# Optimization experiments

Hardware: AMD Instinct MI355X
Metric: run time of the kernel (lower is better)

Reference implementation:

```python
"""One inference step of a hybrid chunk-causal streaming encoder trunk (DEPTH layers).

Each layer is a single mixer sub-layer with parallel head groups (Hymba style):
  h = RMSNorm_pre(x) * (1 + scale(c)) + shift(c)          (adaLN modulation)
  one combined input projection h @ w_in -> columns partitioned into
     stick-breaking group : q, k, v (8 heads x 64) and a SiLU gate (512)
     MLA group            : c_q (384), c_kv (256), shared rotary key (32), SiLU gate (512)
  stick-breaking attention (strictly per-frame causal, no positional encoding)
  multi-head latent attention (block-causal chunk mask, CHUNK = 64, decoupled rotary key)
  branch outputs * SiLU(gate), concatenated -> one output projection w_out
  y = x + gate(c) * RMSNorm_post(out)                   (sandwich norm, adaLN gate)

Inputs:
  x_prompt (BATCH, SEQ, D_MODEL), x_sample (DEC_BATCH, DEC_SEQ, D_MODEL)
  cache_sb_k, cache_sb_v   (DEPTH, DEC_BATCH, PAST_LEN, SB_HEADS, SB_HEAD_DIM)
  cache_mla_ckv            (DEPTH, DEC_BATCH, PAST_LEN, KV_LORA_RANK)   normalised latent
  cache_mla_krope          (DEPTH, DEC_BATCH, PAST_LEN, MLA_ROPE_DIM)   rotated shared key
  c_prompt (BATCH, D_MODEL), c_sample (DEC_BATCH, D_MODEL)
  weights, each with a leading DEPTH axis.
Output tuple:
  (y_prompt (BATCH, SEQ, D_MODEL),
   y_sample (DEC_BATCH, DEC_SEQ, D_MODEL),
   new_sb_k_prompt   (DEPTH, BATCH, SEQ, SB_HEADS, SB_HEAD_DIM),
   new_sb_v_prompt   (DEPTH, BATCH, SEQ, SB_HEADS, SB_HEAD_DIM),
   new_ckv_prompt    (DEPTH, BATCH, SEQ, KV_LORA_RANK),
   new_krope_prompt  (DEPTH, BATCH, SEQ, MLA_ROPE_DIM),
   new_sb_k_sample   (DEPTH, DEC_BATCH, DEC_SEQ, SB_HEADS, SB_HEAD_DIM),
   new_sb_v_sample   (DEPTH, DEC_BATCH, DEC_SEQ, SB_HEADS, SB_HEAD_DIM),
   new_ckv_sample    (DEPTH, DEC_BATCH, DEC_SEQ, KV_LORA_RANK),
   new_krope_sample  (DEPTH, DEC_BATCH, DEC_SEQ, MLA_ROPE_DIM))
"""
import jax, jax.numpy as jnp
from jax import lax

D_MODEL = 1024
BATCH = 32
SEQ = 2048
DEPTH = 1
DEC_BATCH = 16
DEC_SEQ = 64
PAST_LEN = 4096

CHUNK = 64
Q_BLOCK = 128
D_MIX = D_MODEL
SB_WIDTH = D_MIX // 2
MLA_WIDTH = D_MIX - SB_WIDTH
SB_HEAD_DIM = 64
SB_HEADS = SB_WIDTH // SB_HEAD_DIM
MLA_V_DIM = 64
MLA_HEADS = MLA_WIDTH // MLA_V_DIM
MLA_NOPE_DIM = 64
MLA_ROPE_DIM = 32
Q_LORA_RANK = 3 * D_MODEL // 8
KV_LORA_RANK = D_MODEL // 4
ROPE_THETA = 10000.0
EPS = 1e-6
IN_SIZES = (SB_WIDTH, SB_WIDTH, SB_WIDTH, SB_WIDTH,
            Q_LORA_RANK, KV_LORA_RANK, MLA_ROPE_DIM, MLA_WIDTH)
IN_COLS = SB_WIDTH * 4 + Q_LORA_RANK + KV_LORA_RANK + MLA_ROPE_DIM + MLA_WIDTH


def rms_norm(x, g):
    xf = x.astype(jnp.float32)
    y = xf * lax.rsqrt(jnp.mean(xf * xf, axis=-1, keepdims=True) + EPS)
    return (y * g.astype(jnp.float32)).astype(x.dtype)


def rope(x, pos):
    r = x.shape[-1]
    inv_freq = ROPE_THETA ** (-jnp.arange(0, r, 2, dtype=jnp.float32) / r)
    ang = pos.astype(jnp.float32)[:, None] * inv_freq[None, :]
    cos = jnp.cos(ang)[:, None, :]
    sin = jnp.sin(ang)[:, None, :]
    xf = x.astype(jnp.float32)
    x1, x2 = xf[..., : r // 2], xf[..., r // 2:]
    return jnp.concatenate([x1 * cos - x2 * sin, x2 * cos + x1 * sin], axis=-1).astype(x.dtype)


def split_cols(a, sizes):
    out, start = [], 0
    for s in sizes:
        out.append(a[..., start:start + s])
        start += s
    return out


def stick_breaking_block(q, k, v, q_pos, k_pos):
    z = jnp.einsum('bqhd,bkhd->bhqk', q, k).astype(jnp.float32) * (SB_HEAD_DIM ** -0.5)
    causal = k_pos[None, :] < q_pos[:, None]
    log_beta = jax.nn.log_sigmoid(z)
    log_rem = jnp.where(causal, log_beta - z, 0.0)
    tail = lax.cumsum(log_rem, axis=3, reverse=True) - log_rem
    w = jnp.where(causal, jnp.exp(log_beta + tail), 0.0)
    return jnp.einsum('bhqk,bkhd->bqhd', w.astype(v.dtype), v)


def mla_block(q_nope, q_rope, k_nope, k_rope, v, q_pos, k_pos):
    s = (jnp.einsum('bqhn,bkhn->bhqk', q_nope, k_nope)
         + jnp.einsum('bqhr,bkr->bhqk', q_rope, k_rope)).astype(jnp.float32)
    s = s * ((MLA_NOPE_DIM + MLA_ROPE_DIM) ** -0.5)
    visible = (k_pos[None, :] // CHUNK) <= (q_pos[:, None] // CHUNK)
    s = jnp.where(visible, s, jnp.finfo(jnp.float32).min)
    p = jax.nn.softmax(s, axis=-1)
    return jnp.einsum('bhqk,bkhv->bqhv', p.astype(v.dtype), v)


def sweep_query_blocks(fn, qs, kvs, q_pos, k_pos):
    b, t = qs[0].shape[0], qs[0].shape[1]
    if t <= Q_BLOCK:
        return fn(*qs, *kvs, q_pos, k_pos)
    n = t // Q_BLOCK
    qs_b = tuple(jnp.moveaxis(a.reshape(b, n, Q_BLOCK, *a.shape[2:]), 1, 0) for a in qs)

    def one(args):
        blk, pos = args
        return fn(*blk, *kvs, pos, k_pos)

    out = lax.map(one, (qs_b, q_pos.reshape(n, Q_BLOCK)))
    return jnp.moveaxis(out, 0, 1).reshape(b, t, *out.shape[3:])


def mixer_layer(x, c, pos, past_sb_k, past_sb_v, past_ckv, past_krope,
                ada_w, ada_b, pre_g, w_in, q_norm_g, w_uq, kv_norm_g, w_ukv, w_out, post_g):
    b, t, _ = x.shape
    mod = jax.nn.silu(c) @ ada_w + ada_b
    shift, scale, gate = jnp.split(mod[:, None, :], 3, axis=-1)
    h = rms_norm(x, pre_g) * (1.0 + scale) + shift
    proj = h @ w_in
    sb_q, sb_k, sb_v, sb_g, c_q, c_kv, k_rope, mla_g = split_cols(proj, IN_SIZES)
    sb_q = sb_q.reshape(b, t, SB_HEADS, SB_HEAD_DIM)
    sb_k = sb_k.reshape(b, t, SB_HEADS, SB_HEAD_DIM)
    sb_v = sb_v.reshape(b, t, SB_HEADS, SB_HEAD_DIM)
    q = (rms_norm(c_q, q_norm_g) @ w_uq).reshape(b, t, MLA_HEADS, MLA_NOPE_DIM + MLA_ROPE_DIM)
    q_nope = q[..., :MLA_NOPE_DIM]
    q_rope = rope(q[..., MLA_NOPE_DIM:], pos)
    c_kv = rms_norm(c_kv, kv_norm_g)
    k_rope = rope(k_rope[:, :, None, :], pos)[:, :, 0, :]
    if past_sb_k is None:
        all_sb_k, all_sb_v, all_ckv, all_krope, k_pos = sb_k, sb_v, c_kv, k_rope, pos
    else:
        past_len = past_sb_k.shape[1]
        all_sb_k = jnp.concatenate([past_sb_k, sb_k], axis=1)
        all_sb_v = jnp.concatenate([past_sb_v, sb_v], axis=1)
        all_ckv = jnp.concatenate([past_ckv, c_kv], axis=1)
        all_krope = jnp.concatenate([past_krope, k_rope], axis=1)
        k_pos = jnp.concatenate([jnp.arange(past_len, dtype=jnp.int32), pos])
    tk = all_ckv.shape[1]
    kv = (all_ckv @ w_ukv).reshape(b, tk, MLA_HEADS, MLA_NOPE_DIM + MLA_V_DIM)
    k_nope, mla_v = kv[..., :MLA_NOPE_DIM], kv[..., MLA_NOPE_DIM:]
    sb_o = sweep_query_blocks(stick_breaking_block, (sb_q,), (all_sb_k, all_sb_v), pos, k_pos)
    mla_o = sweep_query_blocks(mla_block, (q_nope, q_rope), (k_nope, all_krope, mla_v), pos, k_pos)
    mixed = jnp.concatenate([sb_o.reshape(b, t, SB_WIDTH) * jax.nn.silu(sb_g),
                             mla_o.reshape(b, t, MLA_WIDTH) * jax.nn.silu(mla_g)], axis=-1)
    y = x + gate * rms_norm(mixed @ w_out, post_g)
    return y, sb_k, sb_v, c_kv, k_rope


def setup_inputs(seed: int = 0) -> dict:
    key = jax.random.key(seed)
    ks = jax.random.split(key, 20)
    f32 = jnp.float32
    nrm = lambda k, shape, s=1.0: (jax.random.normal(k, shape, f32) * s)
    return {
        "x_prompt": nrm(ks[0], (BATCH, SEQ, D_MODEL)),
        "x_sample": nrm(ks[1], (DEC_BATCH, DEC_SEQ, D_MODEL)),
        "cache_sb_k": nrm(ks[2], (DEPTH, DEC_BATCH, PAST_LEN, SB_HEADS, SB_HEAD_DIM)),
        "cache_sb_v": nrm(ks[3], (DEPTH, DEC_BATCH, PAST_LEN, SB_HEADS, SB_HEAD_DIM)),
        "cache_mla_ckv": nrm(ks[4], (DEPTH, DEC_BATCH, PAST_LEN, KV_LORA_RANK)),
        "cache_mla_krope": nrm(ks[5], (DEPTH, DEC_BATCH, PAST_LEN, MLA_ROPE_DIM)),
        "c_prompt": nrm(ks[6], (BATCH, D_MODEL)),
        "c_sample": nrm(ks[7], (DEC_BATCH, D_MODEL)),
        "ada_w": nrm(ks[8], (DEPTH, D_MODEL, 3 * D_MODEL), D_MODEL ** -0.5),
        "ada_b": nrm(ks[9], (DEPTH, 3 * D_MODEL), 0.01),
        "pre_norm_g": 1.0 + nrm(ks[10], (DEPTH, D_MODEL), 0.01),
        "w_in": nrm(ks[11], (DEPTH, D_MODEL, IN_COLS), D_MODEL ** -0.5),
        "q_norm_g": 1.0 + nrm(ks[12], (DEPTH, Q_LORA_RANK), 0.01),
        "w_uq": nrm(ks[13], (DEPTH, Q_LORA_RANK, MLA_HEADS * (MLA_NOPE_DIM + MLA_ROPE_DIM)), Q_LORA_RANK ** -0.5),
        "kv_norm_g": 1.0 + nrm(ks[14], (DEPTH, KV_LORA_RANK), 0.01),
        "w_ukv": nrm(ks[15], (DEPTH, KV_LORA_RANK, MLA_HEADS * (MLA_NOPE_DIM + MLA_V_DIM)), KV_LORA_RANK ** -0.5),
        "w_out": nrm(ks[16], (DEPTH, D_MIX, D_MODEL), D_MIX ** -0.5),
        "post_norm_g": 1.0 + nrm(ks[17], (DEPTH, D_MODEL), 0.01),
    }


def reference(x_prompt, x_sample, cache_sb_k, cache_sb_v, cache_mla_ckv, cache_mla_krope,
              c_prompt, c_sample, ada_w, ada_b, pre_norm_g, w_in, q_norm_g, w_uq,
              kv_norm_g, w_ukv, w_out, post_norm_g):
    pos_p = jnp.arange(x_prompt.shape[1], dtype=jnp.int32)
    pos_s = cache_sb_k.shape[2] + jnp.arange(x_sample.shape[1], dtype=jnp.int32)
    yp, ys = x_prompt, x_sample
    sk_p, sv_p, ckv_p, kr_p = [], [], [], []
    sk_s, sv_s, ckv_s, kr_s = [], [], [], []
    for l in range(DEPTH):
        w = (ada_w[l], ada_b[l], pre_norm_g[l], w_in[l], q_norm_g[l], w_uq[l],
             kv_norm_g[l], w_ukv[l], w_out[l], post_norm_g[l])
        yp, a, b_, c_, d_ = mixer_layer(yp, c_prompt, pos_p, None, None, None, None, *w)
        sk_p.append(a); sv_p.append(b_); ckv_p.append(c_); kr_p.append(d_)
        ys, a, b_, c_, d_ = mixer_layer(ys, c_sample, pos_s, cache_sb_k[l], cache_sb_v[l],
                                        cache_mla_ckv[l], cache_mla_krope[l], *w)
        sk_s.append(a); sv_s.append(b_); ckv_s.append(c_); kr_s.append(d_)
    return (yp, ys,
            jnp.stack(sk_p), jnp.stack(sv_p), jnp.stack(ckv_p), jnp.stack(kr_p),
            jnp.stack(sk_s), jnp.stack(sv_s), jnp.stack(ckv_s), jnp.stack(kr_s))
```

## Files before the change

### kernel.hip

```cpp
#include <hip/hip_runtime.h>
#include <hip/hip_cooperative_groups.h>
#include <cstdio>
namespace cg = cooperative_groups;

#define DI __device__ __forceinline__
typedef unsigned short u16;
typedef short bf16x8 __attribute__((ext_vector_type(8)));
typedef short s16x4 __attribute__((ext_vector_type(4)));
typedef float f32x4 __attribute__((ext_vector_type(4)));
typedef float f32x16 __attribute__((ext_vector_type(16)));
typedef unsigned u32x4 __attribute__((ext_vector_type(4)));
typedef unsigned u32x2 __attribute__((ext_vector_type(2)));

constexpr int T_P = 2048, T_S = 64, PAST = 4096;
constexpr int NTOK_P = 65536, NTOK = 66560;
constexpr int TKS = PAST + T_S;
constexpr int NKV = NTOK_P + 16 * TKS;
constexpr int IN_COLS = 3232, NPAD = 3328;
constexpr float EPS = 1e-6f;
constexpr float LOG2E = 1.4426950408889634f;
constexpr float QS_SB = 0.125f * LOG2E;
constexpr float QS_MLA = 0.10206207261596575f * LOG2E;
constexpr float SB_DONE = 7.5e-37f;

// ... 68 lines not shown
                    bool perm, int gtid, int gstride) {
  const int nk8 = K / 8;
  for (int e = gtid; e < NP * nk8; e += gstride) {
    const int pcol = e % NP, k8 = e / NP;
    const int c = perm ? win_src_col(pcol) : pcol;
    float v[8];
#pragma unroll
    for (int i = 0; i < 8; ++i) {
      float x = (c >= 0) ? W[(size_t)(k8 * 8 + i) * N + c] : 0.f;
      if (kscale) x *= kscale[k8 * 8 + i];
      v[i] = x;
    }
    u32x4 o = {pk2(v[0], v[1]), pk2(v[2], v[3]), pk2(v[4], v[5]), pk2(v[6], v[7])};
    *(u32x4*)(Wt + (size_t)pcol * K + k8 * 8) = o;
  }
}

DI void mod_job(const P& p, int job, float* lds) {
  const int cc = job % 48, bh = job / 48;
  const int tid = threadIdx.x, lane = tid & 63, w = tid >> 6;
  float* mod = (float*)(p.ws + OFF_MOD);
  __syncthreads();
  for (int e = tid; e < 24 * 1024; e += 512) {
    const int bl = e >> 10, k = e & 1023;
    const int b = bh * 24 + bl;
    const float cv = b < 32 ? p.c_prompt[b * 1024 + k] : p.c_sample[(b - 32) * 1024 + k];
    lds[k * 24 + bl] = silu_f(cv);
  }
  __syncthreads();
  float acc[24];
#pragma unroll
  for (int i = 0; i < 24; ++i) acc[i] = 0.f;
  const int col = cc * 64 + lane;
  for (int k = w * 128; k < w * 128 + 128; ++k) {
    const float wv = p.ada_w[(size_t)k * 3072 + col];
    const f32x4* s4 = (const f32x4*)(lds + k * 24);
#pragma unroll
    for (int q = 0; q < 6; ++q) {
      const f32x4 s = s4[q];
      acc[q * 4 + 0] += s.x * wv; acc[q * 4 + 1] += s.y * wv; acc[q * 4 + 2] += s.z * wv; acc[q * 4 + 3] += s.w * wv;
    }
  }
  __syncthreads();
#pragma unroll
  for (int i = 0; i < 24; ++i) lds[(w * 24 + i) * 64 + lane] = acc[i];
  __syncthreads();
  for (int e = tid; e < 24 * 64; e += 512) {
    const int bl = e >> 6, l = e & 63;
    float s = 0.f;
#pragma unroll
    for (int ww = 0; ww < 8; ++ww) s += lds[(ww * 24 + bl) * 64 + l];
    const int b = bh * 24 + bl, c = cc * 64 + l;
    mod[b * 3072 + c] = s + p.ada_b[c];
  }
  __syncthreads();
}

DI void phase0(const P& p, char* smem) {
  const int tid = threadIdx.x;
  const int gtid = blockIdx.x * 512 + tid, gstride = gridDim.x * 512;
  if (gtid == 0) { *(int*)(p.ws + OFF_CTR) = 0; }
  for (int job = blockIdx.x; job < 96; job += gridDim.x) mod_job(p, job, (float*)smem);
  transpose_w(p.w_in, 1024, IN_COLS, NPAD, (u16*)(p.ws + OFF_WIN), nullptr, true, gtid, gstride);
  transpose_w(p.w_uq, 384, 768, 768, (u16*)(p.ws + OFF_WUQ), p.q_norm_g, false, gtid, gstride);
  transpose_w(p.w_ukv, 256, 1024, 1024, (u16*)(p.ws + OFF_WUKV), nullptr, false, gtid, gstride);
  transpose_w(p.w_out, 1024, 1024, 1024, (u16*)(p.ws + OFF_WOUT), nullptr, false, gtid, gstride);
  {
    u16* ckv = (u16*)(p.ws + OFF_CKV);
    for (int e = gtid; e < 16 * PAST * 32; e += gstride) {
      const int c8 = e & 31, s = (e >> 5) & 4095, b = e >> 17;
      const f32x4* src = (const f32x4*)(p.cache_ckv + ((size_t)(b * PAST + s) * 256 + c8 * 8));
      const f32x4 a = src[0], c = src[1];
      u32x4 o = {pk2(a.x, a.y), pk2(a.z, a.w), pk2(c.x, c.y), pk2(c.z, c.w)};
      *(u32x4*)(ckv + ((size_t)(NTOK + b * PAST + s) * 256 + c8 * 8)) = o;
    }
    u16* kr = (u16*)(p.ws + OFF_KROPE);
    for (int e = gtid; e < 16 * PAST * 4; e += gstride) {
      const int c8 = e & 3, s = (e >> 2) & 4095, b = e >> 14;
      const f32x4* src = (const f32x4*)(p.cache_krope + ((size_t)(b * PAST + s) * 32 + c8 * 8));
      const f32x4 a = src[0], c = src[1];
      u32x4 o = {pk2(a.x, a.y), pk2(a.z, a.w), pk2(c.x, c.y), pk2(c.z, c.w)};
      *(u32x4*)(kr + ((size_t)(NTOK + b * PAST + s) * 32 + c8 * 8)) = o;
    }
  }
  {
    float* tab = (float*)(p.ws + OFF_ROPE);
    for (int e = gtid; e < 2112 * 16; e += gstride) {
      const int idx = e >> 4, i = e & 15;
      const int pos = idx < 2048 ? idx : PAST + (idx - 2048);
      const float inv = exp2f(-(float)i * (13.287712379549449f / 16.f));
      const float ang = (float)pos * inv;
      tab[idx * 32 + i] = cosf(ang);
      tab[idx * 32 + 16 + i] = sinf(ang);
    }
  }
}

DI void phase1(const P& p) {
  const int lane = threadIdx.x & 63, gw = blockIdx.x * 8 + (threadIdx.x >> 6), ngw = gridDim.x * 8;
  const float* mod = (const float*)(p.ws + OFF_MOD);
  u16* hb = (u16*)(p.ws + OFF_H);
  for (int row = gw; row < NTOK; row += ngw) {
    const float* xr; int bm;
    if (row < NTOK_P) { xr = p.x_prompt + (size_t)row * 1024; bm = row >> 11; }
    else { xr = p.x_sample + (size_t)(row - NTOK_P) * 1024; bm = 32 + ((row - NTOK_P) >> 6); }
    const f32x4* x4 = (const f32x4*)xr;
    const f32x4* sh4 = (const f32x4*)(mod + bm * 3072);
    const f32x4* sc4 = (const f32x4*)(mod + bm * 3072 + 1024);
    const f32x4* g4 = (const f32x4*)p.pre_g;
    f32x4 v[4]; float ss = 0.f;
#pragma unroll
    for (int j = 0; j < 4; ++j) { v[j] = x4[lane + 64 * j]; ss += v[j].x * v[j].x + v[j].y * v[j].y + v[j].z * v[j].z + v[j].w * v[j].w; }
    ss = wave_sum(ss);
    const float r = rsqrtf(ss * (1.f / 1024.f) + EPS);
#pragma unroll
    for (int j = 0; j < 4; ++j) {
      const int c4 = lane + 64 * j;
      const f32x4 g = g4[c4], sc = sc4[c4], sh = sh4[c4];
      const float o0 = v[j].x * r * g.x * (1.f + sc.x) + sh.x;
      const float o1 = v[j].y * r * g.y * (1.f + sc.y) + sh.y;
      const float o2 = v[j].z * r * g.z * (1.f + sc.z) + sh.z;
      const float o3 = v[j].w * r * g.w * (1.f + sc.w) + sh.w;
      u32x2 o = {pk2(o0, o1), pk2(o2, o3)};
      *(u32x2*)(hb + (size_t)row * 1024 + c4 * 4) = o;
    }
  }
}

#define LAS __attribute__((address_space(3)))
constexpr int BM = 256, BK = 64, HALF = 128, HTB = HALF * BK * 2, NXCD = 8, WGM = 8;
constexpr int XCH_OFF = 131072;
DI int lds_byte(int r, int c) { const int st = (r >> 4) * 2 + (c >> 5), rr = r & 15, cc = c & 31, ob = rr * 64 + cc * 2; return st * 1024 + (ob ^ (((ob >> 9) & 1) << 5)); }
DI void stage_rc(int b, int& R, int& C) { const int st = b / 1024, sb = b % 1024, swz = sb ^ (((sb >> 9) & 1) << 5); R = (st >> 1) * 16 + swz / 64; C = (st & 1) * 32 + (swz % 64) / 2; }
DI int perm32(int rho) { const int n = rho >> 4, i = rho & 15; return 8 * (i >> 2) + 4 * n + (i & 3); }

struct Unit { int pm, pn; };
struct StaticOrder {
  int nM, nN, nwg, G, c;
  DI void init(int M, int N, int G_, int c_) { nM = M / BM; nN = N / BM; nwg = nM * nN; G = G_; c = c_; }
  DI bool next(int i, Unit& u) const {
    const long L = (long)i * G + c; if (L >= nwg) return false;
    int wgid = (int)L; { const int q = nwg / NXCD, r = nwg % NXCD, xcd = wgid % NXCD, off = wgid / NXCD; wgid = (xcd < r ? xcd * (q + 1) : r * (q + 1) + (xcd - r) * q) + off; }
    const int nig = WGM * nN, gid = wgid / nig, fm = gid * WGM, gsz = (nM - fm) < WGM ? (nM - fm) : WGM;
    u.pm = fm + ((wgid % nig) % gsz); u.pn = (wgid % nig) / gsz; return true;
  }
};

typedef f32x4 acc_t[2][2][4][2];
template <class Epi>
DI void gemm_phase(LAS unsigned char* lds, const u16* Ag, const u16* Btg, const int K, const StaticOrder& S, const Epi& E) {
  int tid = threadIdx.x; asm volatile("" : "+v"(tid));
  const int wid = __builtin_amdgcn_readfirstlane(tid >> 6), lane = tid & 63, wr = wid >> 2, wc = wid & 3, fr = lane & 15, fq = lane >> 4;
  const int nt = K / BK;
  unsigned voffA[2], voffB[2];
#pragma unroll
  for (int i = 0; i < 2; ++i) { int R, C; stage_rc(tid * 16 + i * 8192, R, C); const int Rb = Epi::PERM ? ((R & ~31) + perm32(R & 31)) : R;
    voffA[i] = (unsigned)(R * K + C) * 2u; voffB[i] = (unsigned)(Rb * K + C) * 2u; }
// ... 101 lines not shown
  }
  __syncthreads();
#pragma unroll
  for (int ai = 0; ai < 2; ++ai)
#pragma unroll
    for (int m = 0; m < 4; ++m) { const f32x4 t = *(const LAS f32x4*)(xch + (128 * ai + 64 * wr + 16 * m + fr) * 4); ss[ai][m] = (t.x + t.y) + (t.z + t.w); }
}

struct EpiG1 {
  static constexpr bool PERM = true;
  P p; LAS unsigned char* lds;
  DI void operator()(const acc_t& acc, const Unit& u, int, int, int, int) const {
    int t_ = threadIdx.x; asm volatile("" : "+v"(t_));
    const int wid_ = __builtin_amdgcn_readfirstlane(t_ >> 6), wr = wid_ >> 2, wc = wid_ & 3, fr = t_ & 15, fq = (t_ >> 4) & 3;
    char* ws_ = p.ws; float* out_ = p.out; asm volatile("" : "+s"(ws_), "+s"(out_));
    (void)out_;
    const int nt = u.pn;
    const bool samp = u.pm >= 256;
    const int row0 = u.pm * 256 + wr * 64 + fr;
    const int rl0 = samp ? row0 - NTOK_P : row0;
    const int c8 = wc * 32 + 8 * fq;
    if (nt < 2) {
      u16* base = (u16*)(ws_ + OFF_SBQ) + nt * 256 + c8;
#pragma unroll
      for (int ai = 0; ai < 2; ++ai)
#pragma unroll
        for (int m = 0; m < 4; ++m) { u16* rp = base + (size_t)(row0 + ai * 128 + m * 16) * 512;
#pragma unroll
          for (int bj = 0; bj < 2; ++bj) *(u32x4*)(rp + bj * 128) = pack8(acc[ai][bj][m][0] * QS_SB, acc[ai][bj][m][1] * QS_SB); }
    } else if (nt < 6) {
      const bool isv = nt >= 4;
      const int cb = (nt & 1) * 256 + c8;
      float* ofb = out_ + (samp ? (isv ? O_SVS : O_SKS) : (isv ? O_SVP : O_SKP)) + cb;
      u16* base = (u16*)(ws_ + (isv ? OFF_SBV : OFF_SBK)) + cb;
#pragma unroll
      for (int ai = 0; ai < 2; ++ai)
#pragma unroll
        for (int m = 0; m < 4; ++m) { u16* rp = base + (size_t)(row0 + ai * 128 + m * 16) * 512; float* of = ofb + (size_t)(rl0 + ai * 128 + m * 16) * 512;
#pragma unroll
          for (int bj = 0; bj < 2; ++bj) { *(f32x4*)(of + bj * 128) = acc[ai][bj][m][0]; *(f32x4*)(of + bj * 128 + 4) = acc[ai][bj][m][1];
            *(u32x4*)(rp + bj * 128) = pack8(acc[ai][bj][m][0], acc[ai][bj][m][1]); } }
    } else if (nt < 8 || nt >= 11) {
      const int cb = (nt < 8 ? (nt - 6) * 256 : 512 + (nt - 11) * 256) + c8;
      u16* base = (u16*)(ws_ + OFF_GATES) + cb;
#pragma unroll
      for (int ai = 0; ai < 2; ++ai)
#pragma unroll
        for (int m = 0; m < 4; ++m) { u16* rp = base + (size_t)(row0 + ai * 128 + m * 16) * 1024;
#pragma unroll
          for (int bj = 0; bj < 2; ++bj) { f32x4 a = acc[ai][bj][m][0], b = acc[ai][bj][m][1];
            a.x = silu_f(a.x); a.y = silu_f(a.y); a.z = silu_f(a.z); a.w = silu_f(a.w); b.x = silu_f(b.x); b.y = silu_f(b.y); b.z = silu_f(b.z); b.w = silu_f(b.w);
            *(u32x4*)(rp + bj * 128) = pack8(a, b); } }
    } else if (nt == 8 || nt == 9) {
      const int part = nt - 8;
      float ss[2][4];
#pragma unroll
      for (int ai = 0; ai < 2; ++ai)
#pragma unroll
        for (int m = 0; m < 4; ++m) { float s = sq4(acc[ai][0][m][0]) + sq4(acc[ai][0][m][1]); if (part == 0) s += sq4(acc[ai][1][m][0]) + sq4(acc[ai][1][m][1]); ss[ai][m] = s; }
      rowsum_xch(ss, (LAS float*)(lds + XCH_OFF), wr, wc, fr, fq);
      float* cqss = (float*)(ws_ + OFF_CQSS) + (size_t)part * NTOK;
      if (wc == 0 && fq == 0) {
#pragma unroll
        for (int ai = 0; ai < 2; ++ai)
#pragma unroll
          for (int m = 0; m < 4; ++m) cqss[row0 + ai * 128 + m * 16] = ss[ai][m];
      }
      u16* base = (u16*)(ws_ + OFF_CQ) + part * 256 + c8;
#pragma unroll
      for (int ai = 0; ai < 2; ++ai)
#pragma unroll
        for (int m = 0; m < 4; ++m) { u16* rp = base + (size_t)(row0 + ai * 128 + m * 16) * 384;
          *(u32x4*)(rp) = pack8(acc[ai][0][m][0], acc[ai][0][m][1]);
          if (part == 0) *(u32x4*)(rp + 128) = pack8(acc[ai][1][m][0], acc[ai][1][m][1]); }
// ... 233 lines not shown
    const u16* base = kv + row * 1024 + hd * 128 + (tid & 7) * 8;
    rkn = *(const u32x4*)base;
    rvv = *(const u32x4*)(base + 64);
    if (tid < 256) rkr = *(const u32x4*)(krope + (trow0 + (tid >> 2)) * 32 + (tid & 3) * 8);
  };
  auto lstore = [&](int buf) {
    char* Kt = smem + buf * MLA_STAGE; char* Vt = Kt + 64 * KS_MLA;
    *(u32x4*)(Kt + (tid >> 3) * KS_MLA + (tid & 7) * 16) = rkn;
    *(u32x4*)(Vt + (tid >> 3) * VS + (tid & 7) * 16) = rvv;
    if (tid < 256) *(u32x4*)(Kt + (tid >> 2) * KS_MLA + 128 + (tid & 3) * 16) = rkr;
  };
  f32x16 o[2];
#pragma unroll
  for (int i = 0; i < 16; ++i) { o[0][i] = 0.f; o[1][i] = 0.f; }
  float mrun = -1e30f, lsum = 0.f;
  gload(0); lstore(0);
  __syncthreads();
  for (int kb = 0; kb < nkb_blk; ++kb) {
    const bool has_next = kb + 1 < nkb_blk;
    if (has_next) gload(kb + 1);
    if (active && kb < nkb_w) {
      const char* Kt = smem + (kb & 1) * MLA_STAGE; const char* Vt = Kt + 64 * KS_MLA;
      f32x16 s[2];
#pragma unroll
      for (int i = 0; i < 16; ++i) { s[0][i] = 0.f; s[1][i] = 0.f; }
      const char* kp = Kt + l32 * KS_MLA + lh * 16;
#pragma unroll
      for (int ks = 0; ks < 6; ++ks) {
        const bf16x8 a0 = *(const bf16x8*)(kp + ks * 32);
        const bf16x8 a1 = *(const bf16x8*)(kp + 32 * KS_MLA + ks * 32);
        s[0] = MFMA32(a0, qf[ks], s[0]);
        s[1] = MFMA32(a1, qf[ks], s[1]);
      }
      float mx = s[0][0];
#pragma unroll
      for (int i = 1; i < 16; ++i) mx = fmaxf(mx, s[0][i]);
#pragma unroll
      for (int i = 0; i < 16; ++i) mx = fmaxf(mx, s[1][i]);
      mx = fmaxf(mx, __shfl_xor(mx, 32));
      const float mn = fmaxf(mrun, mx);
      if (__builtin_amdgcn_ballot_w64(mn > mrun) != 0ull) {
        const float alpha = ex2(mrun - mn);
        lsum *= alpha;
#pragma unroll
        for (int i = 0; i < 16; ++i) { o[0][i] *= alpha; o[1][i] *= alpha; }
      }
      mrun = mn;
      float ps0 = 0.f, ps1 = 0.f;
#pragma unroll
      for (int i = 0; i < 16; ++i) { s[0][i] = ex2(s[0][i] - mn); s[1][i] = ex2(s[1][i] - mn); ps0 += s[0][i]; ps1 += s[1][i]; }
      lsum += ps0 + ps1;
      bf16x8 pb[4];
      pack_p(s, pb);
      pv_step(Vt, pb, o, lane);
    }
    if (has_next) lstore((kb + 1) & 1);
    __syncthreads();
  }
  if (active) {
    const float lt = lsum + __shfl_xor(lsum, 32);
    store_o(p, o, 1.f / lt, tokrow0 + qw0 + l32, 512 + hd * 64, lh);
  }
}

constexpr int SB_NS = 6;
DI void sb_item(const P& p, char* smem, int b, int hd, int q0, bool samp) {
  int tid = threadIdx.x; asm volatile("" : "+v"(tid));
  const int w = __builtin_amdgcn_readfirstlane(tid >> 6), lane = tid & 63, l32 = lane & 31, lh = lane >> 5;
  const int nq = samp ? 64 : 256;
  const bool active = (w * 32 < nq);
  const int qw0 = q0 + w * 32;
  const int qpos_w0 = samp ? PAST + qw0 : qw0;
  const size_t tokrow0 = samp ? (size_t)(NTOK_P + b * 64) : (size_t)b * 2048;
  const int dw = samp ? 64 : (q0 >> 6) + (w >> 1);
  const int d_min = samp ? 64 : (q0 >> 6), d_cnt = samp ? 1 : 4;
  const u16* sbk = (const u16*)(p.ws + OFF_SBK);
  const u16* sbv = (const u16*)(p.ws + OFF_SBV);
  int* flags = (int*)(smem + SB_NS * SB_STAGE);
  bf16x8 qf[4];
  if (active) {
    const u16* qp = (const u16*)(p.ws + OFF_SBQ) + (tokrow0 + qw0 + l32) * 512 + hd * 64 + lh * 8;
#pragma unroll
    for (int ks = 0; ks < 4; ++ks) qf[ks] = *(const bf16x8*)(qp + ks * 16);
  } else {
#pragma unroll
    for (int ks = 0; ks < 4; ++ks) qf[ks] = (bf16x8){0, 0, 0, 0, 0, 0, 0, 0};
  }
  const int r = tid >> 3, c = tid & 7;
  {
    f32x4 pk[4], pv[4];
#pragma unroll
    for (int i = 0; i < 4; ++i) {
      if (i < d_cnt) {
        const size_t row = samp ? (size_t)(NTOK_P + b * 64 + r) : (size_t)b * 2048 + (size_t)(d_min + i) * 64 + r;
        pk[i] = *(const f32x4*)(sbk + row * 512 + hd * 64 + c * 8);
        pv[i] = *(const f32x4*)(sbv + row * 512 + hd * 64 + c * 8);
      }
    }
#pragma unroll
    for (int i = 0; i < 4; ++i) {
      if (i < d_cnt) {
        char* Kt = smem + ((d_min + i) % SB_NS) * SB_STAGE; char* Vt = Kt + 64 * KS_SB;
        *(f32x4*)(Kt + r * KS_SB + c * 16) = pk[i];
        *(f32x4*)(Vt + r * VS + c * 16) = pv[i];
      }
    }
  }
  f32x4 fk0, fk1, fv0, fv1;
  fk0 = fk1 = fv0 = fv1 = (f32x4){0.f, 0.f, 0.f, 0.f};
  auto gload = [&](int kb) {
    if (samp) {
      const size_t off = ((size_t)(b * PAST + kb * 64 + r) * 8 + hd) * 64 + c * 8;
      const f32x4* ks = (const f32x4*)(p.cache_sb_k + off);
      const f32x4* vs = (const f32x4*)(p.cache_sb_v + off);
      fk0 = ks[0]; fk1 = ks[1]; fv0 = vs[0]; fv1 = vs[1];
    } else {
      const size_t row = (size_t)b * 2048 + (size_t)kb * 64 + r;
      fk0 = *(const f32x4*)(sbk + row * 512 + hd * 64 + c * 8);
      fv0 = *(const f32x4*)(sbv + row * 512 + hd * 64 + c * 8);
    }
  };
  auto lstore = [&](int kb) {
    char* Kt = smem + (kb % SB_NS) * SB_STAGE; char* Vt = Kt + 64 * KS_SB;
    if (samp) {
      u32x4 k = {pk2(fk0.x, fk0.y), pk2(fk0.z, fk0.w), pk2(fk1.x, fk1.y), pk2(fk1.z, fk1.w)};
      u32x4 v = {pk2(fv0.x, fv0.y), pk2(fv0.z, fv0.w), pk2(fv1.x, fv1.y), pk2(fv1.z, fv1.w)};
      *(u32x4*)(Kt + r * KS_SB + c * 16) = k;
      *(u32x4*)(Vt + r * VS + c * 16) = v;
    } else {
      *(f32x4*)(Kt + r * KS_SB + c * 16) = fk0;
      *(f32x4*)(Vt + r * VS + c * 16) = fv0;
    }
  };
  f32x16 o[2];
#pragma unroll
  for (int i = 0; i < 16; ++i) { o[0][i] = 0.f; o[1][i] = 0.f; }
  float Pg = 1.f;
  bool done = false;
  __syncthreads();
  for (int t = 0;; ++t) {
    const int kbn = d_min - (t + 1);
    const bool has_next = kbn >= 0;
    if (has_next) gload(kbn);
    const int kbw = dw - t;
    if (active && !done && kbw >= 0) {
      const char* Kt = smem + (kbw % SB_NS) * SB_STAGE; const char* Vt = Kt + 64 * KS_SB;
      f32x16 s[2];
#pragma unroll
      for (int i = 0; i < 16; ++i) { s[0][i] = 0.f; s[1][i] = 0.f; }
      const char* kp = Kt + l32 * KS_SB + lh * 16;
#pragma unroll
      for (int ks = 0; ks < 4; ++ks) {
        const bf16x8 a0 = *(const bf16x8*)(kp + ks * 32);
        const bf16x8 a1 = *(const bf16x8*)(kp + 32 * KS_SB + ks * 32);
        s[0] = MFMA32(a0, qf[ks], s[0]);
        s[1] = MFMA32(a1, qf[ks], s[1]);
      }
      const int qpos = qpos_w0 + l32;
      const int kt0 = kbw * 64 + lh * 4;
      const bool diag = (kbw * 64 + 63 >= qpos_w0);
      f32x16 om[2];
#pragma unroll
      for (int mt = 0; mt < 2; ++mt)
#pragma unroll
        for (int i = 0; i < 16; ++i) {
          const float z = __builtin_amdgcn_fmed3f(s[mt][i], -126.f, 126.f);
          const float e = ex2(-z);
          float bt = __builtin_amdgcn_rcpf(1.f + e);
          float omv = e * bt;
          if (diag) {
            const bool cz = (kt0 + mt * 32 + (i >> 2) * 8 + (i & 3)) < qpos;
            bt = cz ? bt : 0.f;
            omv = cz ? omv : 1.f;
          }
          s[mt][i] = bt; om[mt][i] = omv;
        }
      float R[8], Ro[8];
#pragma unroll
      for (int k8 = 0; k8 < 8; ++k8) {
        const int mt = k8 >> 2, g = k8 & 3;
        R[k8] = (om[mt][4 * g] * om[mt][4 * g + 1]) * (om[mt][4 * g + 2] * om[mt][4 * g + 3]);
      }
#pragma unroll
      for (int k8 = 0; k8 < 8; ++k8) Ro[k8] = __shfl_xor(R[k8], 32);
#pragma unroll
      for (int k8 = 7; k8 >= 0; --k8) {
        const int mt = k8 >> 2, g = k8 & 3;
        const float t3 = lh == 0 ? Pg * Ro[k8] : Pg;
        const float t2 = t3 * om[mt][4 * g + 3];
        const float t1 = t2 * om[mt][4 * g + 2];
        const float t0 = t1 * om[mt][4 * g + 1];
        s[mt][4 * g + 3] *= t3;
        s[mt][4 * g + 2] *= t2;
        s[mt][4 * g + 1] *= t1;
        s[mt][4 * g + 0] *= t0;
        Pg *= R[k8] * Ro[k8];
      }
      bf16x8 pb[4];
      pack_p(s, pb);
      pv_step(Vt, pb, o, lane);
      done = (__builtin_amdgcn_ballot_w64(Pg < SB_DONE) == ~0ull);
    }
    if (lane == 0) flags[(t & 1) * 8 + w] = (!active || done || kbw < 1) ? 1 : 0;
    if (has_next) lstore(kbn);
    __syncthreads();
    int alld = 1;
#pragma unroll
    for (int i = 0; i < 8; ++i) alld &= flags[(t & 1) * 8 + i];
    if (alld) break;
  }
  if (active) store_o(p, o, 1.f, tokrow0 + qw0 + l32, hd * 64, lh);
}

DI void attn_phase(const P& p, char* smem) {
  __shared__ int s_item;
  int* ctr = (int*)(p.ws + OFF_CTR);
  constexpr int N_MS = 128, N_SS = 128, N_MP = 2048, N_SP = 2048;
  for (;;) {
    __syncthreads();
    if (threadIdx.x == 0) s_item = atomicAdd(ctr, 1);
    __syncthreads();
    int item = s_item;
    if (item >= N_MS + N_SS + N_MP + N_SP) break;
    if (item < N_MS) { mla_item(p, smem, item >> 3, item & 7, 0, true); continue; }
    item -= N_MS;
    if (item < N_SS) { sb_item(p, smem, item >> 3, item & 7, 0, true); continue; }
    item -= N_SS;
    if (item < N_MP) { const int qt = 7 - (item >> 8), bh = item & 255; mla_item(p, smem, bh >> 3, bh & 7, qt * 256, false); continue; }
    item -= N_MP;
    { const int qt = 7 - (item >> 8), bh = item & 255; sb_item(p, smem, bh >> 3, bh & 7, qt * 256, false); }
  }
}

DI void phase_fin(const P& p) {
  const int lane = threadIdx.x & 63, gw = blockIdx.x * 8 + (threadIdx.x >> 6), ngw = gridDim.x * 8;
  const float* mod = (const float*)(p.ws + OFF_MOD);
  const float* rss = (const float*)(p.ws + OFF_ROWSS);
  const u16* outp = (const u16*)(p.ws + OFF_GATES);
  for (int row = gw; row < NTOK; row += ngw) {
    const float* xr; int bm;
    if (row < NTOK_P) { xr = p.x_prompt + (size_t)row * 1024; bm = row >> 11; }
    else { xr = p.x_sample + (size_t)(row - NTOK_P) * 1024; bm = 32 + ((row - NTOK_P) >> 6); }
    const float ss = (rss[row] + rss[NTOK + row]) + (rss[2 * NTOK + row] + rss[3 * NTOK + row]);
    const float r = rsqrtf(ss * (1.f / 1024.f) + EPS);
    const f32x4* x4 = (const f32x4*)xr;
    const f32x4* gt4 = (const f32x4*)(mod + bm * 3072 + 2048);
    const f32x4* pg4 = (const f32x4*)p.post_g;
    const u32x2* o2 = (const u32x2*)(outp + (size_t)row * 1024);
    f32x4* y4 = (f32x4*)(p.out + (size_t)row * 1024);
#pragma unroll
    for (int j = 0; j < 4; ++j) {
      const int c4 = lane + 64 * j;
      const f32x4 x = x4[c4], gt = gt4[c4], pg = pg4[c4];
      const u32x2 ov = o2[c4];
      f32x4 y;
      y.x = x.x + gt.x * (bflo(ov.x) * r * pg.x);
      y.y = x.y + gt.y * (bfhi(ov.x) * r * pg.y);
      y.z = x.z + gt.z * (bflo(ov.y) * r * pg.z);
      y.w = x.w + gt.w * (bfhi(ov.y) * r * pg.w);
      y4[c4] = y;
    }
  }
}

__global__ void __launch_bounds__(512) sbmla_fwd(P p, int ph_lo, int ph_hi) {
  extern __shared__ __attribute__((aligned(16))) char smem[];
  cg::grid_group grid = cg::this_grid();
#ifndef REP_PHASE
#define REP_PHASE -1
#endif
#define PHASE(i, call) if (ph_lo <= (i) && (i) < ph_hi) { call; \
    if (REP_PHASE == (i)) { grid.sync(); if ((i) == 4) { if (blockIdx.x == 0 && threadIdx.x == 0) *(int*)(p.ws + OFF_CTR) = 0; grid.sync(); } call; } \
    if ((i) + 1 < ph_hi) grid.sync(); }
  PHASE(0, phase0(p, smem))
  PHASE(1, phase1(p))
  PHASE(2, gemm_g1(p, smem))
  PHASE(3, gemm_g23(p, smem))
  PHASE(4, attn_phase(p, smem))
  PHASE(5, gemm_g4(p, smem))
  PHASE(6, phase_fin(p))
#undef PHASE
}

#ifndef N_LAUNCH_SPLIT
#define N_LAUNCH_SPLIT 0
#endif

extern "C" void kernel_launch(void* const* d_in, const int* in_sizes, int n_in, void* d_out, int out_size, void* d_ws, size_t ws_size,
                              hipStream_t stream) {
  static int grid_blocks = 0;
  if (grid_blocks == 0) {
    if (n_in != 18 || ws_size < WS_END) { fprintf(stderr, "kernel_launch: unexpected n_in %d or ws_size %zu (need %zu)\n", n_in, ws_size, (size_t)WS_END); grid_blocks = -1; return; }
    int dev = 0, cus = 0, per_cu = 0;
// ... 31 lines not shown
```

Measured before the change: 1.797 ms.

## Batch row loops, lazy softmax rescale, drop bf16 SB KV copy, prefetch work items

Several unrelated changes land together. The ada projection loop now preloads 16 weights at a time. Weight transposes are split onto blocks that skip the modulation jobs. The pre- and post-norm row loops handle two rows per wave. The GEMM epilogue no longer writes a bf16 copy of the stick-breaking K/V, so attention reads the fp32 outputs and packs them to bf16 itself. MLA softmax skips the running-max update unless the partial sum overflows, the diagonal masking in stick-breaking attention is moved into a wave-uniform branch, and the next work item is fetched from the atomic counter before the current item runs. Together these aim to cut memory traffic, latency stalls and redundant math, at the cost of doubling fp32 K/V reads in attention and a numerically looser softmax.

```diff
diff --git a/kernel.hip b/kernel.hip
--- a/kernel.hip
+++ b/kernel.hip
@@ -124,13 +124,18 @@
 #pragma unroll
   for (int i = 0; i < 24; ++i) acc[i] = 0.f;
   const int col = cc * 64 + lane;
-  for (int k = w * 128; k < w * 128 + 128; ++k) {
-    const float wv = p.ada_w[(size_t)k * 3072 + col];
-    const f32x4* s4 = (const f32x4*)(lds + k * 24);
-#pragma unroll
-    for (int q = 0; q < 6; ++q) {
-      const f32x4 s = s4[q];
-      acc[q * 4 + 0] += s.x * wv; acc[q * 4 + 1] += s.y * wv; acc[q * 4 + 2] += s.z * wv; acc[q * 4 + 3] += s.w * wv;
+  for (int k = w * 128; k < w * 128 + 128; k += 16) {
+    float wv[16];
+#pragma unroll
+    for (int u = 0; u < 16; ++u) wv[u] = p.ada_w[(size_t)(k + u) * 3072 + col];
+#pragma unroll
+    for (int u = 0; u < 16; ++u) {
+      const f32x4* s4 = (const f32x4*)(lds + (k + u) * 24);
+#pragma unroll
+      for (int q = 0; q < 6; ++q) {
+        const f32x4 s = s4[q];
+        acc[q * 4 + 0] += s.x * wv[u]; acc[q * 4 + 1] += s.y * wv[u]; acc[q * 4 + 2] += s.z * wv[u]; acc[q * 4 + 3] += s.w * wv[u];
+      }
     }
   }
   __syncthreads();
@@ -150,9 +155,11 @@
 
 DI void phase0(const P& p, char* smem) {
   const int tid = threadIdx.x;
-  const int gtid = blockIdx.x * 512 + tid, gstride = gridDim.x * 512;
-  if (gtid == 0) { *(int*)(p.ws + OFF_CTR) = 0; }
+  if (blockIdx.x == 0 && tid < 32) { ((int*)(p.ws + OFF_CTR))[tid] = 0; }
   for (int job = blockIdx.x; job < 96; job += gridDim.x) mod_job(p, job, (float*)smem);
+  const bool split = gridDim.x >= 192;
+  if (split && blockIdx.x < 96) return;
+  const int gtid = (split ? blockIdx.x - 96 : blockIdx.x) * 512 + tid, gstride = (split ? gridDim.x - 96 : gridDim.x) * 512;
   transpose_w(p.w_in, 1024, IN_COLS, NPAD, (u16*)(p.ws + OFF_WIN), nullptr, true, gtid, gstride);
   transpose_w(p.w_uq, 384, 768, 768, (u16*)(p.ws + OFF_WUQ), p.q_norm_g, false, gtid, gstride);
   transpose_w(p.w_ukv, 256, 1024, 1024, (u16*)(p.ws + OFF_WUKV), nullptr, false, gtid, gstride);
@@ -192,29 +199,33 @@
   const int lane = threadIdx.x & 63, gw = blockIdx.x * 8 + (threadIdx.x >> 6), ngw = gridDim.x * 8;
   const float* mod = (const float*)(p.ws + OFF_MOD);
   u16* hb = (u16*)(p.ws + OFF_H);
-  for (int row = gw; row < NTOK; row += ngw) {
+  const f32x4* g4 = (const f32x4*)p.pre_g;
+  for (int row = gw * 2; row < NTOK; row += ngw * 2) {
     const float* xr; int bm;
     if (row < NTOK_P) { xr = p.x_prompt + (size_t)row * 1024; bm = row >> 11; }
     else { xr = p.x_sample + (size_t)(row - NTOK_P) * 1024; bm = 32 + ((row - NTOK_P) >> 6); }
     const f32x4* x4 = (const f32x4*)xr;
     const f32x4* sh4 = (const f32x4*)(mod + bm * 3072);
     const f32x4* sc4 = (const f32x4*)(mod + bm * 3072 + 1024);
-    const f32x4* g4 = (const f32x4*)p.pre_g;
-    f32x4 v[4]; float ss = 0.f;
-#pragma unroll
-    for (int j = 0; j < 4; ++j) { v[j] = x4[lane + 64 * j]; ss += v[j].x * v[j].x + v[j].y * v[j].y + v[j].z * v[j].z + v[j].w * v[j].w; }
-    ss = wave_sum(ss);
-    const float r = rsqrtf(ss * (1.f / 1024.f) + EPS);
+    f32x4 v[2][4]; float ss0 = 0.f, ss1 = 0.f;
+#pragma unroll
+    for (int j = 0; j < 4; ++j) { v[0][j] = x4[lane + 64 * j]; v[1][j] = x4[256 + lane + 64 * j]; }
+#pragma unroll
+    for (int j = 0; j < 4; ++j) {
+      ss0 += v[0][j].x * v[0][j].x + v[0][j].y * v[0][j].y + v[0][j].z * v[0][j].z + v[0][j].w * v[0][j].w;
+      ss1 += v[1][j].x * v[1][j].x + v[1][j].y * v[1][j].y + v[1][j].z * v[1][j].z + v[1][j].w * v[1][j].w;
+    }
+#pragma unroll
+    for (int o = 1; o < 64; o <<= 1) { ss0 += __shfl_xor(ss0, o); ss1 += __shfl_xor(ss1, o); }
+    const float r0 = rsqrtf(ss0 * (1.f / 1024.f) + EPS), r1 = rsqrtf(ss1 * (1.f / 1024.f) + EPS);
 #pragma unroll
     for (int j = 0; j < 4; ++j) {
       const int c4 = lane + 64 * j;
       const f32x4 g = g4[c4], sc = sc4[c4], sh = sh4[c4];
-      const float o0 = v[j].x * r * g.x * (1.f + sc.x) + sh.x;
-      const float o1 = v[j].y * r * g.y * (1.f + sc.y) + sh.y;
-      const float o2 = v[j].z * r * g.z * (1.f + sc.z) + sh.z;
-      const float o3 = v[j].w * r * g.w * (1.f + sc.w) + sh.w;
-      u32x2 o = {pk2(o0, o1), pk2(o2, o3)};
-      *(u32x2*)(hb + (size_t)row * 1024 + c4 * 4) = o;
+      const f32x4 m = g * (sc + 1.f);
+      const f32x4 a = v[0][j] * r0 * m + sh, bq = v[1][j] * r1 * m + sh;
+      *(u32x2*)(hb + (size_t)row * 1024 + c4 * 4) = (u32x2){pk2(a.x, a.y), pk2(a.z, a.w)};
+      *(u32x2*)(hb + (size_t)(row + 1) * 1024 + c4 * 4) = (u32x2){pk2(bq.x, bq.y), pk2(bq.z, bq.w)};
     }
   }
 }
@@ -382,14 +393,13 @@
       const bool isv = nt >= 4;
       const int cb = (nt & 1) * 256 + c8;
       float* ofb = out_ + (samp ? (isv ? O_SVS : O_SKS) : (isv ? O_SVP : O_SKP)) + cb;
-      u16* base = (u16*)(ws_ + (isv ? OFF_SBV : OFF_SBK)) + cb;
 #pragma unroll
       for (int ai = 0; ai < 2; ++ai)
 #pragma unroll
-        for (int m = 0; m < 4; ++m) { u16* rp = base + (size_t)(row0 + ai * 128 + m * 16) * 512; float* of = ofb + (size_t)(rl0 + ai * 128 + m * 16) * 512;
+        for (int m = 0; m < 4; ++m) { float* of = ofb + (size_t)(rl0 + ai * 128 + m * 16) * 512;
 #pragma unroll
           for (int bj = 0; bj < 2; ++bj) { *(f32x4*)(of + bj * 128) = acc[ai][bj][m][0]; *(f32x4*)(of + bj * 128 + 4) = acc[ai][bj][m][1];
-            *(u32x4*)(rp + bj * 128) = pack8(acc[ai][bj][m][0], acc[ai][bj][m][1]); } }
+          } }
     } else if (nt < 8 || nt >= 11) {
       const int cb = (nt < 8 ? (nt - 6) * 256 : 512 + (nt - 11) * 256) + c8;
       u16* base = (u16*)(ws_ + OFF_GATES) + cb;
@@ -689,26 +699,32 @@
         s[0] = MFMA32(a0, qf[ks], s[0]);
         s[1] = MFMA32(a1, qf[ks], s[1]);
       }
-      float mx = s[0][0];
-#pragma unroll
-      for (int i = 1; i < 16; ++i) mx = fmaxf(mx, s[0][i]);
-#pragma unroll
-      for (int i = 0; i < 16; ++i) mx = fmaxf(mx, s[1][i]);
-      mx = fmaxf(mx, __shfl_xor(mx, 32));
-      const float mn = fmaxf(mrun, mx);
-      if (__builtin_amdgcn_ballot_w64(mn > mrun) != 0ull) {
+      f32x16 e[2];
+      float ps0 = 0.f, ps1 = 0.f;
+      bool redo = (kb == 0);
+      if (!redo) {
+#pragma unroll
+        for (int i = 0; i < 16; ++i) { e[0][i] = ex2(s[0][i] - mrun); e[1][i] = ex2(s[1][i] - mrun); ps0 += e[0][i]; ps1 += e[1][i]; }
+        redo = (__builtin_amdgcn_ballot_w64(!(ps0 + ps1 < 1e18f)) != 0ull);
+      }
+      if (redo) {
+        float mx = fmaxf(s[0][0], s[1][0]);
+#pragma unroll
+        for (int i = 1; i < 16; ++i) mx = fmaxf(mx, fmaxf(s[0][i], s[1][i]));
+        mx = fmaxf(mx, __shfl_xor(mx, 32));
+        const float mn = fmaxf(mrun, mx);
         const float alpha = ex2(mrun - mn);
         lsum *= alpha;
 #pragma unroll
         for (int i = 0; i < 16; ++i) { o[0][i] *= alpha; o[1][i] *= alpha; }
-      }
-      mrun = mn;
-      float ps0 = 0.f, ps1 = 0.f;
-#pragma unroll
-      for (int i = 0; i < 16; ++i) { s[0][i] = ex2(s[0][i] - mn); s[1][i] = ex2(s[1][i] - mn); ps0 += s[0][i]; ps1 += s[1][i]; }
+        mrun = mn;
+        ps0 = 0.f; ps1 = 0.f;
+#pragma unroll
+        for (int i = 0; i < 16; ++i) { e[0][i] = ex2(s[0][i] - mn); e[1][i] = ex2(s[1][i] - mn); ps0 += e[0][i]; ps1 += e[1][i]; }
+      }
       lsum += ps0 + ps1;
       bf16x8 pb[4];
-      pack_p(s, pb);
+      pack_p(e, pb);
       pv_step(Vt, pb, o, lane);
     }
     if (has_next) lstore((kb + 1) & 1);
@@ -731,8 +747,6 @@
   const size_t tokrow0 = samp ? (size_t)(NTOK_P + b * 64) : (size_t)b * 2048;
   const int dw = samp ? 64 : (q0 >> 6) + (w >> 1);
   const int d_min = samp ? 64 : (q0 >> 6), d_cnt = samp ? 1 : 4;
-  const u16* sbk = (const u16*)(p.ws + OFF_SBK);
-  const u16* sbv = (const u16*)(p.ws + OFF_SBV);
   int* flags = (int*)(smem + SB_NS * SB_STAGE);
   bf16x8 qf[4];
   if (active) {
@@ -744,50 +758,43 @@
     for (int ks = 0; ks < 4; ++ks) qf[ks] = (bf16x8){0, 0, 0, 0, 0, 0, 0, 0};
   }
   const int r = tid >> 3, c = tid & 7;
+  const float* nk = p.out + (samp ? O_SKS : O_SKP);
+  const float* nv = p.out + (samp ? O_SVS : O_SVP);
+  auto src_off = [&](int kb) -> size_t {
+    return samp ? (kb < 64 ? ((size_t)(b * PAST + kb * 64 + r) * 8 + hd) * 64 + c * 8 : (size_t)(b * 64 + r) * 512 + hd * 64 + c * 8)
+                : ((size_t)b * 2048 + (size_t)kb * 64 + r) * 512 + hd * 64 + c * 8;
+  };
   {
-    f32x4 pk[4], pv[4];
+    f32x4 pk[4][2], pv[4][2];
 #pragma unroll
     for (int i = 0; i < 4; ++i) {
       if (i < d_cnt) {
-        const size_t row = samp ? (size_t)(NTOK_P + b * 64 + r) : (size_t)b * 2048 + (size_t)(d_min + i) * 64 + r;
-        pk[i] = *(const f32x4*)(sbk + row * 512 + hd * 64 + c * 8);
-        pv[i] = *(const f32x4*)(sbv + row * 512 + hd * 64 + c * 8);
+        const size_t off = src_off(d_min + i);
+        const f32x4* ks = (const f32x4*)(nk + off); const f32x4* vs = (const f32x4*)(nv + off);
+        pk[i][0] = ks[0]; pk[i][1] = ks[1]; pv[i][0] = vs[0]; pv[i][1] = vs[1];
       }
     }
 #pragma unroll
     for (int i = 0; i < 4; ++i) {
       if (i < d_cnt) {
         char* Kt = smem + ((d_min + i) % SB_NS) * SB_STAGE; char* Vt = Kt + 64 * KS_SB;
-        *(f32x4*)(Kt + r * KS_SB + c * 16) = pk[i];
-        *(f32x4*)(Vt + r * VS + c * 16) = pv[i];
+        *(u32x4*)(Kt + r * KS_SB + c * 16) = pack8(pk[i][0], pk[i][1]);
+        *(u32x4*)(Vt + r * VS + c * 16) = pack8(pv[i][0], pv[i][1]);
       }
     }
   }
   f32x4 fk0, fk1, fv0, fv1;
   fk0 = fk1 = fv0 = fv1 = (f32x4){0.f, 0.f, 0.f, 0.f};
   auto gload = [&](int kb) {
-    if (samp) {
-      const size_t off = ((size_t)(b * PAST + kb * 64 + r) * 8 + hd) * 64 + c * 8;
-      const f32x4* ks = (const f32x4*)(p.cache_sb_k + off);
-      const f32x4* vs = (const f32x4*)(p.cache_sb_v + off);
-      fk0 = ks[0]; fk1 = ks[1]; fv0 = vs[0]; fv1 = vs[1];
-    } else {
-      const size_t row = (size_t)b * 2048 + (size_t)kb * 64 + r;
-      fk0 = *(const f32x4*)(sbk + row * 512 + hd * 64 + c * 8);
-      fv0 = *(const f32x4*)(sbv + row * 512 + hd * 64 + c * 8);
-    }
+    const size_t off = src_off(kb);
+    const f32x4* ks = (const f32x4*)((samp ? p.cache_sb_k : nk) + off);
+    const f32x4* vs = (const f32x4*)((samp ? p.cache_sb_v : nv) + off);
+    fk0 = ks[0]; fk1 = ks[1]; fv0 = vs[0]; fv1 = vs[1];
   };
   auto lstore = [&](int kb) {
     char* Kt = smem + (kb % SB_NS) * SB_STAGE; char* Vt = Kt + 64 * KS_SB;
-    if (samp) {
-      u32x4 k = {pk2(fk0.x, fk0.y), pk2(fk0.z, fk0.w), pk2(fk1.x, fk1.y), pk2(fk1.z, fk1.w)};
-      u32x4 v = {pk2(fv0.x, fv0.y), pk2(fv0.z, fv0.w), pk2(fv1.x, fv1.y), pk2(fv1.z, fv1.w)};
-      *(u32x4*)(Kt + r * KS_SB + c * 16) = k;
-      *(u32x4*)(Vt + r * VS + c * 16) = v;
-    } else {
-      *(f32x4*)(Kt + r * KS_SB + c * 16) = fk0;
-      *(f32x4*)(Vt + r * VS + c * 16) = fv0;
-    }
+    *(u32x4*)(Kt + r * KS_SB + c * 16) = pack8(fk0, fk1);
+    *(u32x4*)(Vt + r * VS + c * 16) = pack8(fv0, fv1);
   };
   f32x16 o[2];
 #pragma unroll
@@ -823,15 +830,19 @@
         for (int i = 0; i < 16; ++i) {
           const float z = __builtin_amdgcn_fmed3f(s[mt][i], -126.f, 126.f);
           const float e = ex2(-z);
-          float bt = __builtin_amdgcn_rcpf(1.f + e);
-          float omv = e * bt;
-          if (diag) {
+          const float bt = __builtin_amdgcn_rcpf(1.f + e);
+          s[mt][i] = bt; om[mt][i] = e * bt;
+        }
+      if (__builtin_amdgcn_readfirstlane((int)diag)) {
+#pragma unroll
+        for (int mt = 0; mt < 2; ++mt)
+#pragma unroll
+          for (int i = 0; i < 16; ++i) {
             const bool cz = (kt0 + mt * 32 + (i >> 2) * 8 + (i & 3)) < qpos;
-            bt = cz ? bt : 0.f;
-            omv = cz ? omv : 1.f;
+            s[mt][i] = cz ? s[mt][i] : 0.f;
+            om[mt][i] = cz ? om[mt][i] : 1.f;
           }
-          s[mt][i] = bt; om[mt][i] = omv;
-        }
+      }
       float R[8], Ro[8];
 #pragma unroll
       for (int k8 = 0; k8 < 8; ++k8) {
@@ -872,20 +883,22 @@
 DI void attn_phase(const P& p, char* smem) {
   __shared__ int s_item;
   int* ctr = (int*)(p.ws + OFF_CTR);
-  constexpr int N_MS = 128, N_SS = 128, N_MP = 2048, N_SP = 2048;
-  for (;;) {
+  constexpr int N_MS = 128, N_SS = 128, N_MP = 2048, N_SP = 2048, N_ALL = N_MS + N_SS + N_MP + N_SP;
+  if (threadIdx.x == 0) s_item = atomicAdd(ctr, 1);
+  __syncthreads();
+  int item = s_item;
+  while (item < N_ALL) {
     __syncthreads();
-    if (threadIdx.x == 0) s_item = atomicAdd(ctr, 1);
+    int nxt = 0;
+    if (threadIdx.x == 0) nxt = atomicAdd(ctr, 1);
+    int it = item;
+    if (it < N_MS) { mla_item(p, smem, it >> 3, it & 7, 0, true); }
+    else if ((it -= N_MS) < N_SS) { sb_item(p, smem, it >> 3, it & 7, 0, true); }
+    else if ((it -= N_SS) < N_MP) { const int qt = 7 - (it >> 8), bh = it & 255; mla_item(p, smem, bh >> 3, bh & 7, qt * 256, false); }
+    else { it -= N_MP; const int qt = 7 - (it >> 8), bh = it & 255; sb_item(p, smem, bh >> 3, bh & 7, qt * 256, false); }
+    if (threadIdx.x == 0) s_item = nxt;
     __syncthreads();
-    int item = s_item;
-    if (item >= N_MS + N_SS + N_MP + N_SP) break;
-    if (item < N_MS) { mla_item(p, smem, item >> 3, item & 7, 0, true); continue; }
-    item -= N_MS;
-    if (item < N_SS) { sb_item(p, smem, item >> 3, item & 7, 0, true); continue; }
-    item -= N_SS;
-    if (item < N_MP) { const int qt = 7 - (item >> 8), bh = item & 255; mla_item(p, smem, bh >> 3, bh & 7, qt * 256, false); continue; }
-    item -= N_MP;
-    { const int qt = 7 - (item >> 8), bh = item & 255; sb_item(p, smem, bh >> 3, bh & 7, qt * 256, false); }
+    item = s_item;
   }
 }
 
@@ -894,28 +907,33 @@
   const float* mod = (const float*)(p.ws + OFF_MOD);
   const float* rss = (const float*)(p.ws + OFF_ROWSS);
   const u16* outp = (const u16*)(p.ws + OFF_GATES);
-  for (int row = gw; row < NTOK; row += ngw) {
+  const f32x4* pg4 = (const f32x4*)p.post_g;
+  for (int row = gw * 2; row < NTOK; row += ngw * 2) {
     const float* xr; int bm;
     if (row < NTOK_P) { xr = p.x_prompt + (size_t)row * 1024; bm = row >> 11; }
     else { xr = p.x_sample + (size_t)(row - NTOK_P) * 1024; bm = 32 + ((row - NTOK_P) >> 6); }
-    const float ss = (rss[row] + rss[NTOK + row]) + (rss[2 * NTOK + row] + rss[3 * NTOK + row]);
-    const float r = rsqrtf(ss * (1.f / 1024.f) + EPS);
     const f32x4* x4 = (const f32x4*)xr;
+    const u32x2* o2 = (const u32x2*)(outp + (size_t)row * 1024);
+    f32x4 xv[2][4]; u32x2 ov[2][4];
+#pragma unroll
+    for (int j = 0; j < 4; ++j) { xv[0][j] = x4[lane + 64 * j]; xv[1][j] = x4[256 + lane + 64 * j]; ov[0][j] = o2[lane + 64 * j]; ov[1][j] = o2[256 + lane + 64 * j]; }
+    const float s0 = (rss[row] + rss[NTOK + row]) + (rss[2 * NTOK + row] + rss[3 * NTOK + row]);
+    const float s1 = (rss[row + 1] + rss[NTOK + row + 1]) + (rss[2 * NTOK + row + 1] + rss[3 * NTOK + row + 1]);
+    const float r0 = rsqrtf(s0 * (1.f / 1024.f) + EPS), r1 = rsqrtf(s1 * (1.f / 1024.f) + EPS);
     const f32x4* gt4 = (const f32x4*)(mod + bm * 3072 + 2048);
-    const f32x4* pg4 = (const f32x4*)p.post_g;
-    const u32x2* o2 = (const u32x2*)(outp + (size_t)row * 1024);
     f32x4* y4 = (f32x4*)(p.out + (size_t)row * 1024);
 #pragma unroll
     for (int j = 0; j < 4; ++j) {
       const int c4 = lane + 64 * j;
-      const f32x4 x = x4[c4], gt = gt4[c4], pg = pg4[c4];
-      const u32x2 ov = o2[c4];
+      const f32x4 m = gt4[c4] * pg4[c4];
+      const f32x4 m0 = m * r0, m1 = m * r1;
       f32x4 y;
-      y.x = x.x + gt.x * (bflo(ov.x) * r * pg.x);
-      y.y = x.y + gt.y * (bfhi(ov.x) * r * pg.y);
-      y.z = x.z + gt.z * (bflo(ov.y) * r * pg.z);
-      y.w = x.w + gt.w * (bfhi(ov.y) * r * pg.w);
+      y.x = xv[0][j].x + m0.x * bflo(ov[0][j].x); y.y = xv[0][j].y + m0.y * bfhi(ov[0][j].x);
+      y.z = xv[0][j].z + m0.z * bflo(ov[0][j].y); y.w = xv[0][j].w + m0.w * bfhi(ov[0][j].y);
       y4[c4] = y;
+      y.x = xv[1][j].x + m1.x * bflo(ov[1][j].x); y.y = xv[1][j].y + m1.y * bfhi(ov[1][j].x);
+      y.z = xv[1][j].z + m1.z * bflo(ov[1][j].y); y.w = xv[1][j].w + m1.w * bfhi(ov[1][j].y);
+      y4[256 + c4] = y;
     }
   }
 }
```

After: 1.688 ms. 6.0% less time.
